# Optimization experiments

Measured on AMD Instinct MI355X. Metric: run time of the kernel, lower is better.

The kernel has to match this reference:

```python
import math
import jax
import jax.numpy as jnp
from jax import lax
import numpy as np

D_MODEL = 1024
BATCH = 32
SEQ = 2048
DEPTH = 2

CHUNK = 64
Q_BLOCK = 128
ROPE_THETA = 10000.0
NORM_EPS = 1e-6

DA_HEADS = 4
DA_QK_DIM = 64
DA_V_DIM = 2 * DA_QK_DIM
DA_WIDTH = DA_HEADS * DA_V_DIM

HG_HEADS = 4
HG_DIM = 128
HG_WIDTH = HG_HEADS * HG_DIM

RW_HEADS = 8
RW_DIM = 64
RW_WIDTH = RW_HEADS * RW_DIM
RW_DECAY_LORA = 64
RW_A_LORA = 64
RW_V_LORA = 32
RW_GATE_LORA = 128
RW_GN_EPS = 64e-5
RW_COLS = (RW_WIDTH, RW_WIDTH, RW_WIDTH, RW_DECAY_LORA, RW_A_LORA, RW_GATE_LORA)
RW_SHIFT_WIDTH = sum(RW_COLS)
RW_SPLIT_IDX = tuple(np.cumsum(RW_COLS)[:-1].tolist())

N_BRANCHES = 3
FFN_HIDDEN = -(-8 * D_MODEL // (3 * 256)) * 256
ADA_WIDTH = 6 * D_MODEL

COL_SIZES = (
    2 * DA_HEADS * DA_QK_DIM, 2 * DA_HEADS * DA_QK_DIM, DA_WIDTH,
    HG_WIDTH, HG_WIDTH, HG_WIDTH, HG_WIDTH,
    RW_SHIFT_WIDTH,
    N_BRANCHES * D_MODEL,
)
IN_COLS = sum(COL_SIZES)
SPLIT_IDX = tuple(np.cumsum(COL_SIZES)[:-1].tolist())


def rms_norm(x, w, eps=NORM_EPS):
    xf = x.astype(jnp.float32)
    y = xf * lax.rsqrt(jnp.mean(xf * xf, axis=-1, keepdims=True) + eps)
    return (y * w.astype(jnp.float32)).astype(x.dtype)


def rope_tables(positions):
    inv_freq = ROPE_THETA ** (-jnp.arange(0, DA_QK_DIM, 2, dtype=jnp.float32) / DA_QK_DIM)
    ang = positions.astype(jnp.float32)[..., None] * inv_freq
    return jnp.cos(ang), jnp.sin(ang)


def apply_rope(x, cos, sin):
    cos = cos[:, :, None, None, :]
    sin = sin[:, :, None, None, :]
    x1, x2 = jnp.split(x, 2, axis=-1)
    return jnp.concatenate([x1 * cos - x2 * sin, x2 * cos + x1 * sin], axis=-1)


def diff_attention(q, k, v, cos, sin, lam_vecs, subln_w, layer_idx):
    Bn, Sn = q.shape[0], q.shape[1]
    q = apply_rope(q.reshape(Bn, Sn, DA_HEADS, 2, DA_QK_DIM).astype(jnp.float32), cos, sin) * (DA_QK_DIM ** -0.5)
    k = apply_rope(k.reshape(Bn, Sn, DA_HEADS, 2, DA_QK_DIM).astype(jnp.float32), cos, sin)
    v = v.reshape(Bn, Sn, DA_HEADS, DA_V_DIM).astype(jnp.float32)
    lam_init = 0.8 - 0.6 * math.exp(-0.3 * layer_idx)
    lv = lam_vecs.astype(jnp.float32)
    lam = jnp.exp(jnp.sum(lv[0] * lv[1])) - jnp.exp(jnp.sum(lv[2] * lv[3])) + lam_init
    outs = []
    for blk in range(Sn // Q_BLOCK):
        start = blk * Q_BLOCK
        end = start + Q_BLOCK
        s = jnp.einsum('bqhme,bkhme->bhmqk', q[:, start:end], k[:, :end])
        q_chunk = (start + jnp.arange(Q_BLOCK)) // CHUNK
        k_chunk = jnp.arange(end) // CHUNK
        allowed = k_chunk[None, :] <= q_chunk[:, None]
        p = jax.nn.softmax(jnp.where(allowed, s, -jnp.inf), axis=-1)
        pd = p[:, :, 0] - lam * p[:, :, 1]
        outs.append(jnp.einsum('bhqk,bkhd->bqhd', pd, v[:, :end]))
    o = jnp.concatenate(outs, axis=1)
    o = rms_norm(o, subln_w) * (1.0 - lam_init)
    return o.reshape(Bn, Sn, DA_WIDTH)


def hgrn2(f_pre, i_in, q_in, g_in, lb, norm_w):
    Bn, Sn = f_pre.shape[0], f_pre.shape[1]
    nc = Sn // CHUNK
    z = f_pre.astype(jnp.float32)
    lb = lb.astype(jnp.float32)
    log_f = jnp.logaddexp(jnp.log(lb), jnp.log1p(-lb) + jax.nn.log_sigmoid(z))
    key = (1.0 - lb) * jax.nn.sigmoid(-z)

    def to_chunks(t):
        return t.astype(jnp.float32).reshape(Bn, nc, CHUNK, HG_HEADS, HG_DIM).transpose(1, 0, 3, 2, 4)

    causal = jnp.tril(jnp.ones((CHUNK, CHUNK), dtype=bool))

    def chunk_step(state, inp):
        qc, kc, vc, lfc = inp
        b = jnp.cumsum(lfc, axis=2)
        rel = jnp.where(causal[:, :, None], b[:, :, :, None, :] - b[:, :, None, :, :], -jnp.inf)
        scores = jnp.einsum('bhqd,bhkd,bhqkd->bhqk', qc, kc, jnp.exp(rel))
        o_intra = jnp.einsum('bhqk,bhkv->bhqv', scores, vc)
        o_inter = jnp.einsum('bhqd,bhdv->bhqv', qc * jnp.exp(b), state)
        b_last = b[:, :, -1:, :]
        new_state = jnp.exp(b_last)[:, :, 0, :, None] * state + jnp.einsum(
            'bhkd,bhkv->bhdv', kc * jnp.exp(b_last - b), vc)
        return new_state, o_intra + o_inter

    s0 = jnp.zeros((Bn, HG_HEADS, HG_DIM, HG_DIM), jnp.float32)
    _, o = lax.scan(chunk_step, s0, (to_chunks(q_in), to_chunks(key), to_chunks(i_in), to_chunks(log_f)))
    o = o.transpose(1, 0, 3, 2, 4).reshape(Bn, Sn, HG_HEADS, HG_DIM)
    g = jax.nn.silu(g_in.astype(jnp.float32)).reshape(Bn, Sn, HG_HEADS, HG_DIM)
    return (rms_norm(o, norm_w) * g).reshape(Bn, Sn, HG_WIDTH)


def rwkv7(u, mu, w0, w2, a0, a2, g2, k_k, k_a, r_k, gn_w, gn_b, v_first, v_res):
    Bn, Sn = u.shape[0], u.shape[1]
    u = u.astype(jnp.float32)
    u_prev = jnp.pad(u, ((0, 0), (1, 0), (0, 0)))[:, :-1]
    u = u + (u_prev - u) * mu
    r, k, v, w_lo, a_lo, g_lo = jnp.split(u, RW_SPLIT_IDX, axis=-1)
    w = -jax.nn.softplus(-(w0 + jnp.tanh(w_lo) @ w2)) - 0.5
    decay = jnp.exp(-jnp.exp(w))
    a = jax.nn.sigmoid(a0 + a_lo @ a2)
    g = jax.nn.sigmoid(g_lo) @ g2
    if v_res is None:
        v_first = v
    else:
        v0, v1, v2 = v_res
        v = v + (v_first - v) * jax.nn.sigmoid(v0 + (v @ v1) @ v2)

    def heads(t):
        return t.reshape(Bn, Sn, RW_HEADS, RW_DIM)

    kk = heads(k * k_k)
    kk = kk * lax.rsqrt(jnp.maximum(jnp.sum(kk * kk, axis=-1, keepdims=True), 1e-24))
    k = k * (1.0 + (a - 1.0) * k_a)
    r_h, k_h, v_h, w_h, a_h = heads(r), heads(k), heads(v), heads(decay), heads(a)

    def step(state, inp):
        r_t, w_t, k_t, v_t, kk_t, a_t = inp
        sa = jnp.einsum('bhvk,bhk->bhv', state, -kk_t)
        state = (state * w_t[:, :, None, :] + sa[..., None] * (kk_t * a_t)[:, :, None, :]
                 + v_t[..., None] * k_t[:, :, None, :])
        return state, jnp.einsum('bhvk,bhk->bhv', state, r_t)

    s0 = jnp.zeros((Bn, RW_HEADS, RW_DIM, RW_DIM), jnp.float32)
    xs = tuple(t.transpose(1, 0, 2, 3) for t in (r_h, w_h, k_h, v_h, kk, a_h))
    _, o = lax.scan(step, s0, xs)
    o = o.transpose(1, 0, 2, 3)
    mean = jnp.mean(o, axis=-1, keepdims=True)
    var = jnp.mean(jnp.square(o - mean), axis=-1, keepdims=True)
    o = (o - mean) * lax.rsqrt(var + RW_GN_EPS) * gn_w.reshape(RW_HEADS, RW_DIM) + gn_b.reshape(RW_HEADS, RW_DIM)
    o = o + jnp.sum(r_h * k_h * r_k, axis=-1, keepdims=True) * v_h
    return o.reshape(Bn, Sn, RW_WIDTH) * g, v_first


def setup_inputs(seed: int = 0) -> dict:
    key = jax.random.key(seed)
    keys = jax.random.split(key, 40)
    counter = [0]

    def nk():
        counter[0] += 1
        return keys[counter[0] - 1]

    def normal(shape, scale):
        return jax.random.normal(nk(), shape, jnp.float32) * scale

    L, D = DEPTH, D_MODEL
    x = normal((BATCH, SEQ, D), 1.0)
    c = normal((BATCH, D), 1.0)
    offset = jax.random.randint(nk(), (BATCH, 1), 0, 1024, dtype=jnp.int32)
    positions = offset + jnp.arange(SEQ, dtype=jnp.int32)[None, :]
    return {
        "x": x,
        "c": c,
        "positions": positions,
        "ada_w": normal((L, D, ADA_WIDTH), 0.5 * D ** -0.5),
        "ada_b": normal((L, ADA_WIDTH), 0.01),
        "norm_mix_w": 1.0 + normal((L, D), 0.05),
        "norm_ffn_w": 1.0 + normal((L, D), 0.05),
        "w_in": normal((L, D, IN_COLS), D ** -0.5),
        "da_lambda": normal((L, 4, DA_QK_DIM), 0.1),
        "da_subln_w": 1.0 + normal((L, DA_V_DIM), 0.05),
        "hg_lb": normal((L, HG_WIDTH), 0.5),
        "hg_norm_w": 1.0 + normal((L, HG_DIM), 0.05),
        "rw_mu": jax.random.uniform(nk(), (L, RW_SHIFT_WIDTH), jnp.float32, 0.0, 1.0),
        "rw_w0": jax.random.uniform(nk(), (L, RW_WIDTH), jnp.float32, -6.0, -1.0),
        "rw_w2": normal((L, RW_DECAY_LORA, RW_WIDTH), RW_DECAY_LORA ** -0.5),
        "rw_a0": normal((L, RW_WIDTH), 0.1),
        "rw_a2": normal((L, RW_A_LORA, RW_WIDTH), RW_A_LORA ** -0.5),
        "rw_g2": normal((L, RW_GATE_LORA, RW_WIDTH), RW_GATE_LORA ** -0.5),
        "rw_k_k": 0.85 + normal((L, RW_WIDTH), 0.05),
        "rw_k_a": 1.0 + normal((L, RW_WIDTH), 0.05),
        "rw_r_k": normal((L, RW_HEADS, RW_DIM), 0.1),
        "rw_gn_w": 1.0 + normal((L, RW_WIDTH), 0.05),
        "rw_gn_b": normal((L, RW_WIDTH), 0.01),
        "rw_v0": normal((L - 1, RW_WIDTH), 0.1),
        "rw_v1": normal((L - 1, RW_WIDTH, RW_V_LORA), RW_WIDTH ** -0.5),
        "rw_v2": normal((L - 1, RW_V_LORA, RW_WIDTH), RW_V_LORA ** -0.5),
        "w_branch_a": normal((L, DA_WIDTH, D), DA_WIDTH ** -0.5),
        "w_branch_b": normal((L, HG_WIDTH, D), HG_WIDTH ** -0.5),
        "w_branch_c": normal((L, RW_WIDTH, D), RW_WIDTH ** -0.5),
        "w_out": normal((L, D, D), D ** -0.5),
        "ffn_w_in": normal((L, D, 2 * FFN_HIDDEN), D ** -0.5),
        "ffn_w_out": normal((L, FFN_HIDDEN, D), FFN_HIDDEN ** -0.5),
        "final_norm_w": 1.0 + normal((D,), 0.05),
    }


def reference(x, c, positions, ada_w, ada_b, norm_mix_w, norm_ffn_w, w_in, da_lambda, da_subln_w,
              hg_lb, hg_norm_w, rw_mu, rw_w0, rw_w2, rw_a0, rw_a2, rw_g2, rw_k_k, rw_k_a, rw_r_k,
              rw_gn_w, rw_gn_b, rw_v0, rw_v1, rw_v2, w_branch_a, w_branch_b, w_branch_c, w_out,
              ffn_w_in, ffn_w_out, final_norm_w):
    dt = x.dtype
    cos, sin = rope_tables(positions)
    lb_all = jnp.cumsum(jax.nn.softmax(hg_lb.astype(jnp.float32), axis=0), axis=0)
    lb_all = lb_all - lb_all[0]
    c_act = jax.nn.silu(c.astype(jnp.float32))
    v_first = None
    for l in range(DEPTH):
        ada = c_act @ ada_w[l].astype(jnp.float32) + ada_b[l].astype(jnp.float32)
        shift1, scale1, gate1, shift2, scale2, gate2 = [t[:, None, :] for t in jnp.split(ada, 6, axis=-1)]

        h = rms_norm(x, norm_mix_w[l]).astype(jnp.float32) * (1.0 + scale1) + shift1
        u = h.astype(dt) @ w_in[l]
        da_q, da_k, da_v, hg_f, hg_i, hg_q, hg_g, rw_u, gates = jnp.split(u, SPLIT_IDX, axis=-1)
        o_a = diff_attention(da_q, da_k, da_v, cos, sin, da_lambda[l], da_subln_w[l], l)
        o_b = hgrn2(hg_f, hg_i, hg_q, hg_g, lb_all[l], hg_norm_w[l])
        v_res = None if l == 0 else (rw_v0[l - 1], rw_v1[l - 1], rw_v2[l - 1])
        o_c, v_first = rwkv7(rw_u, rw_mu[l], rw_w0[l], rw_w2[l], rw_a0[l], rw_a2[l], rw_g2[l],
                             rw_k_k[l], rw_k_a[l], rw_r_k[l], rw_gn_w[l], rw_gn_b[l], v_first, v_res)
        g_a, g_b, g_c = jnp.split(jax.nn.sigmoid(gates.astype(jnp.float32)), N_BRANCHES, axis=-1)
        merged = g_a * (o_a @ w_branch_a[l]) + g_b * (o_b @ w_branch_b[l]) + g_c * (o_c @ w_branch_c[l])
        mix = merged.astype(dt) @ w_out[l]
        x = x + (gate1 * mix).astype(dt)

# ... rest of the reference not shown
```

## Files before the change

### kernel.hip

```cpp
#include <hip/hip_runtime.h>
#include <hip/hip_cooperative_groups.h>
#include <stdint.h>
#include <cstdio>
namespace cg = cooperative_groups;

typedef unsigned short bf16_t;
typedef short bf16x8 __attribute__((ext_vector_type(8)));
typedef float f32x4 __attribute__((ext_vector_type(4)));
typedef float f32x2 __attribute__((ext_vector_type(2)));
#define DEV __device__ __forceinline__
#define PHASE __device__ __forceinline__

#ifndef SINGLE_LAUNCH
#define SINGLE_LAUNCH 1
#endif

constexpr int T_TOK = 65536, DM = 1024, SEQ = 2048, US = 4864, ADAW = 6144, FFH = 2816;
constexpr size_t WIN = 0, WBA = 8650752, WBB = 9175040, WBC = 9699328, WOUT = 10223616, WFI = 11272192,
                 WFO = 17039360, WLAYER = 19922944;
constexpr int SMEM_BYTES = 80896;
constexpr int NPHASE = 20;

struct Params {
  const float* x; const float* c; const int* pos;
// ... 244 lines not shown
  }
}

PHASE void phase_norm(const float* __restrict__ x, const float* __restrict__ w, const float* __restrict__ ada_l,
                    int shift_off, int scale_off, bf16_t* __restrict__ h) {
  const int tid = opaque_tid();
  const int lane = tid & 63, wave = tid >> 6;
  for (int row = blockIdx.x * 4 + wave; row < T_TOK; row += gridDim.x * 4) {
    const float* xr = x + (size_t)row * DM;
    float4 v[4]; float ss = 0.f;
#pragma unroll
    for (int i = 0; i < 4; ++i) { v[i] = *(const float4*)(xr + i * 256 + lane * 4); ss += v[i].x * v[i].x + v[i].y * v[i].y + v[i].z * v[i].z + v[i].w * v[i].w; }
    ss = wave_sum(ss);
    const float rstd = rsqrtf(ss * (1.f / DM) + 1e-6f);
    const float* ad = ada_l + (size_t)(row / SEQ) * ADAW;
#pragma unroll
    for (int i = 0; i < 4; ++i) {
      const int col = i * 256 + lane * 4;
      const float4 ww = *(const float4*)(w + col), sc = *(const float4*)(ad + scale_off + col), sh = *(const float4*)(ad + shift_off + col);
      const float o0 = v[i].x * rstd * ww.x * (1.f + sc.x) + sh.x, o1 = v[i].y * rstd * ww.y * (1.f + sc.y) + sh.y;
      const float o2 = v[i].z * rstd * ww.z * (1.f + sc.z) + sh.z, o3 = v[i].w * rstd * ww.w * (1.f + sc.w) + sh.w;
      *(uint2*)(h + (size_t)row * DM + col) = make_uint2(pack2(o0, o1), pack2(o2, o3));
    }
  }
}

PHASE void phase_final(float* __restrict__ x, const float* __restrict__ w) {
  const int tid = opaque_tid();
  const int lane = tid & 63, wave = tid >> 6;
  for (int row = blockIdx.x * 4 + wave; row < T_TOK; row += gridDim.x * 4) {
    float* xr = x + (size_t)row * DM;
    float4 v[4]; float ss = 0.f;
#pragma unroll
    for (int i = 0; i < 4; ++i) { v[i] = *(const float4*)(xr + i * 256 + lane * 4); ss += v[i].x * v[i].x + v[i].y * v[i].y + v[i].z * v[i].z + v[i].w * v[i].w; }
    ss = wave_sum(ss);
    const float rstd = rsqrtf(ss * (1.f / DM) + 1e-6f);
#pragma unroll
    for (int i = 0; i < 4; ++i) {
      const int col = i * 256 + lane * 4;
      const float4 ww = *(const float4*)(w + col);
      *(float4*)(xr + col) = make_float4(v[i].x * rstd * ww.x, v[i].y * rstd * ww.y, v[i].z * rstd * ww.z, v[i].w * rstd * ww.w);
    }
  }
}

PHASE void phase_gemm_in(const Params& p, int l, char* smem) {
  const bf16_t* Wt = p.wt + (size_t)l * WLAYER + WIN;
  float* Cs = (float*)smem;
  const int tid = opaque_tid();
  for (int it = 0;; ++it) {
    int tm, tn;
    if (!tile_for(it, 256, 42, tm, tn)) break;
    f32x4 acc[8][4];
    gemm_tile256(tid, p.h + (size_t)tm * 256 * DM, DM, Wt + (size_t)tn * 128 * DM, DM, DM, smem, acc);
    const size_t row0 = (size_t)tm * 256;
#pragma unroll
    for (int ps = 0; ps < 2; ++ps) {
      if (ps == 0) stage_half<0>(tid, Cs, acc); else stage_half<1>(tid, Cs, acc);
      __syncthreads();
      if (tn < 8) {
        const float qs = (tn < 4) ? 0.125f : 1.f;
        const int ch = tid & 15, g = ch >> 3, cc = ch & 7;
        if (cc < 4) {
#pragma unroll 1
          for (int i = 0; i < 8; ++i) {
            const int r = (tid >> 4) + i * 16;
            const size_t grow = row0 + RMAP(r, ps);
            const float pos = (float)p.pos[grow];
            const float* c1 = Cs + r * 132 + g * 64 + cc * 8;
            float o1[8], o2[8];
#pragma unroll
            for (int e = 0; e < 8; ++e) {
              const float x1 = c1[e], x2 = c1[32 + e];
              const float inv = exp2f(-(float)(cc * 8 + e) * 0.41524101186092029f);
              float rev = pos * inv * 0.15915494309189535f;
              rev -= rintf(rev);
              const float sn = __builtin_amdgcn_sinf(rev), cs = __builtin_amdgcn_cosf(rev);
              o1[e] = (x1 * cs - x2 * sn) * qs; o2[e] = (x2 * cs + x1 * sn) * qs;
            }
            bf16_t* d = p.u + grow * US + tn * 128 + g * 64 + cc * 8;
            *(uint4*)d = PACK8(o1);
            *(uint4*)(d + 32) = PACK8(o2);
          }
        }
      } else if (tn < 12) {
        const int b = (int)(row0 / SEQ), s0 = (int)(row0 % SEQ), vc0 = (tn - 8) * 128;
        const int rch = tid & 15;
#pragma unroll 1
        for (int i = 0; i < 8; ++i) {
          const int c = (tid >> 4) + i * 16;
          float f[8];
#pragma unroll
          for (int j = 0; j < 8; ++j) f[j] = Cs[(rch * 8 + j) * 132 + c];
          *(uint4*)(p.vT + ((size_t)b * 512 + vc0 + c) * SEQ + s0 + RMAP(rch * 8, ps)) = PACK8(f);
        }
      } else {
        const int ch = tid & 15;
#pragma unroll 1
        for (int i = 0; i < 8; ++i) {
          const int r = (tid >> 4) + i * 16;
          const float4 a = *(const float4*)(Cs + r * 132 + ch * 8), b = *(const float4*)(Cs + r * 132 + ch * 8 + 4);
          *(uint4*)(p.u + (row0 + RMAP(r, ps)) * US + tn * 128 - 512 + ch * 8) = make_uint4(pack2(a.x, a.y), pack2(a.z, a.w), pack2(b.x, b.y), pack2(b.z, b.w));
        }
      }
      __syncthreads();
    }
  }
}

PHASE void phase_vlo(const Params& p, int l, char* smem) {
  float* vs = (float*)smem;
  const int tid = opaque_tid();
  const float* mu = p.rw_mu + (size_t)l * 1792 + 1024;
  const float* v1 = p.rw_v1;
  for (int item = blockIdx.x; item < T_TOK / 32; item += gridDim.x) {
    const size_t tok0 = (size_t)item * 32;
    __syncthreads();
#pragma unroll 1
    for (int i = 0; i < 8; ++i) {
      const int c = tid + i * 256;
      const int t = c >> 6, cc = c & 63;
      const size_t tok = tok0 + t;
      const uint4 cur = *(const uint4*)(p.u + tok * US + 3072 + 1024 + cc * 8);
      uint4 prv = make_uint4(0, 0, 0, 0);
      if ((tok % SEQ) != 0) prv = *(const uint4*)(p.u + (tok - 1) * US + 3072 + 1024 + cc * 8);
      float a[8], b[8];
      UNPACK8(cur, a); UNPACK8(prv, b);
#pragma unroll
      for (int e = 0; e < 8; ++e) vs[t * 512 + cc * 8 + e] = a[e] + (b[e] - a[e]) * mu[cc * 8 + e];
    }
    __syncthreads();
    const int j = tid & 31, tg = tid >> 5;
    float acc[4] = {0.f, 0.f, 0.f, 0.f};
    for (int k0 = 0; k0 < 512; k0 += 16) {
      float w[16];
#pragma unroll
      for (int kk = 0; kk < 16; ++kk) w[kk] = v1[(k0 + kk) * 32 + j];
#pragma unroll
      for (int kk = 0; kk < 16; ++kk)
#pragma unroll
        for (int i = 0; i < 4; ++i) acc[i] += vs[(tg * 4 + i) * 512 + k0 + kk] * w[kk];
    }
#pragma unroll
    for (int i = 0; i < 4; ++i) p.vlo[(tok0 + tg * 4 + i) * 32 + j] = acc[i];
  }
}

PHASE void att_item(const Params& p, int l, int item, char* smem) {
  const int qc = 31 - (item >> 7);
  const int bh = item & 127, b = bh >> 2, h = bh & 3;
  const int tid = opaque_tid(), lane = tid & 63, wave = tid >> 6, fr = lane & 15, fq = lane >> 4;
  const int m = wave >> 1, rh = wave & 1;
  bf16_t* Ks = (bf16_t*)smem;
  bf16_t* Vt = Ks + 2 * 64 * 72;
  bf16_t* Ps = Vt + 128 * 72;
  float* Ox = (float*)smem;
  const size_t tok0 = (size_t)b * SEQ + (size_t)qc * 64;
  const float* lv = p.da_lambda + (size_t)l * 256;
  float d1 = 0.f, d2 = 0.f;
  for (int i = 0; i < 64; ++i) { d1 += lv[i] * lv[64 + i]; d2 += lv[128 + i] * lv[192 + i]; }
  const float lam_init = 0.8f - 0.6f * __expf(-0.3f * (float)l);
  const float lam = __expf(d1) - __expf(d2) + lam_init;

  bf16x8 qf[2][2];
#pragma unroll
  for (int mt = 0; mt < 2; ++mt)
#pragma unroll
    for (int ks = 0; ks < 2; ++ks)
      qf[mt][ks] = *(const bf16x8*)(p.u + (tok0 + rh * 32 + mt * 16 + fr) * US + h * 128 + m * 64 + ks * 32 + fq * 8);
  f32x4 o[2][8];
  float mx[2][4], ls[2][4];
#pragma unroll
  for (int mt = 0; mt < 2; ++mt) {
#pragma unroll
    for (int n = 0; n < 8; ++n) o[mt][n] = (f32x4){0.f, 0.f, 0.f, 0.f};
#pragma unroll
    for (int j = 0; j < 4; ++j) { mx[mt][j] = -1e30f; ls[mt][j] = 0.f; }
  }
  bf16_t* Pw = Ps + wave * 32 * 72;
  for (int kt = 0; kt <= qc; ++kt) {
    __syncthreads();
#pragma unroll
    for (int i = 0; i < 4; ++i) {
      const int c = tid + i * 256;
      const int mm = c >> 9, key = (c >> 3) & 63, cc = c & 7;
      *(uint4*)(Ks + (mm * 64 + key) * 72 + cc * 8) =
          *(const uint4*)(p.u + ((size_t)b * SEQ + kt * 64 + key) * US + 512 + h * 128 + mm * 64 + cc * 8);
    }
#pragma unroll
    for (int i = 0; i < 4; ++i) {
      const int c = tid + i * 256;
      const int dim = c >> 3, cc = c & 7;
      *(uint4*)(Vt + dim * 72 + cc * 8) = *(const uint4*)(p.vT + ((size_t)b * 512 + h * 128 + dim) * SEQ + kt * 64 + cc * 8);
    }
    __syncthreads();
    f32x4 s[2][4];
#pragma unroll
    for (int mt = 0; mt < 2; ++mt)
#pragma unroll
      for (int n = 0; n < 4; ++n) s[mt][n] = (f32x4){0.f, 0.f, 0.f, 0.f};
#pragma unroll
    for (int ks = 0; ks < 2; ++ks)
#pragma unroll
      for (int n = 0; n < 4; ++n) {
        const bf16x8 kf = *(const bf16x8*)(Ks + (m * 64 + n * 16 + fr) * 72 + ks * 32 + fq * 8);
#pragma unroll
        for (int mt = 0; mt < 2; ++mt) s[mt][n] = MFMA(qf[mt][ks], kf, s[mt][n]);
      }
#pragma unroll
    for (int mt = 0; mt < 2; ++mt)
#pragma unroll
      for (int j = 0; j < 4; ++j) {
        float tmax = fmaxf(fmaxf(s[mt][0][j], s[mt][1][j]), fmaxf(s[mt][2][j], s[mt][3][j]));
        tmax = red16_max(tmax);
        const float mnew = fmaxf(mx[mt][j], tmax);
        const float alpha = __expf(mx[mt][j] - mnew);
        float rs = 0.f;
#pragma unroll
        for (int n = 0; n < 4; ++n) {
          const float pv = __expf(s[mt][n][j] - mnew);
          rs += pv;
          Pw[(mt * 16 + fq * 4 + j) * 72 + n * 16 + fr] = f2bf(pv);
        }
        rs = red16_sum(rs);
        ls[mt][j] = ls[mt][j] * alpha + rs;
        mx[mt][j] = mnew;
#pragma unroll
        for (int n = 0; n < 8; ++n) o[mt][n][j] *= alpha;
      }
    __syncthreads();
#pragma unroll
    for (int ks = 0; ks < 2; ++ks) {
      bf16x8 pf[2];
#pragma unroll
      for (int mt = 0; mt < 2; ++mt) pf[mt] = *(const bf16x8*)(Pw + (mt * 16 + fr) * 72 + ks * 32 + fq * 8);
#pragma unroll
      for (int n = 0; n < 8; ++n) {
        const bf16x8 vf = *(const bf16x8*)(Vt + (n * 16 + fr) * 72 + ks * 32 + fq * 8);
#pragma unroll
        for (int mt = 0; mt < 2; ++mt) o[mt][n] = MFMA(pf[mt], vf, o[mt][n]);
      }
    }
  }
  __syncthreads();
#pragma unroll
  for (int mt = 0; mt < 2; ++mt)
#pragma unroll
    for (int j = 0; j < 4; ++j) {
      const float inv = 1.f / ls[mt][j];
#pragma unroll
      for (int n = 0; n < 8; ++n) o[mt][n][j] *= inv;
    }
  if (m == 1) {
#pragma unroll
    for (int mt = 0; mt < 2; ++mt)
#pragma unroll
      for (int n = 0; n < 8; ++n)
#pragma unroll
        for (int j = 0; j < 4; ++j) Ox[(rh * 32 + mt * 16 + fq * 4 + j) * 132 + n * 16 + fr] = o[mt][n][j];
  }
  __syncthreads();
  if (m == 0) {
    const float* sw = p.da_subln_w + (size_t)l * 128;
    float wv[8];
#pragma unroll
    for (int n = 0; n < 8; ++n) wv[n] = sw[n * 16 + fr] * (1.f - lam_init);
#pragma unroll
    for (int mt = 0; mt < 2; ++mt)
#pragma unroll
      for (int j = 0; j < 4; ++j) {
        float ss = 0.f;
        float d[8];
#pragma unroll
        for (int n = 0; n < 8; ++n) {
          d[n] = o[mt][n][j] - lam * Ox[(rh * 32 + mt * 16 + fq * 4 + j) * 132 + n * 16 + fr];
          ss += d[n] * d[n];
        }
        ss = red16_sum(ss);
        const float rstd = rsqrtf(ss * (1.f / 128.f) + 1e-6f);
        bf16_t* dst = p.u + (tok0 + rh * 32 + mt * 16 + fq * 4 + j) * US + h * 128 + fr;
#pragma unroll
        for (int n = 0; n < 8; ++n) dst[n * 16] = f2bf(d[n] * rstd * wv[n]);
      }
  }
  __syncthreads();
}

PHASE void hgrn_item(const Params& p, int l, int item, char* smem) {
  const int b = item >> 2, h = item & 3;
  const int tid = opaque_tid(), lane = tid & 63, wave = tid >> 6, fr = lane & 15, fq = lane >> 4;
  bf16_t* Qs = (bf16_t*)smem;
  bf16_t* Kn = Qs + 32 * 136;
  bf16_t* KT = Kn + 32 * 136;
  bf16_t* VT = KT + 128 * 40;
  bf16_t* Ps = VT + 128 * 40;
  bf16_t* ST = Ps + 32 * 40;
  float* lfb = (float*)ST;
  float* red = (float*)(ST + 128 * 136);
  float* blast = red + 64;
  const int t_ = tid >> 3, d0 = (tid & 7) * 16;
  float lbv[16];
#pragma unroll
  for (int i = 0; i < 16; ++i) {
    const int c = h * 128 + d0 + i;
    lbv[i] = (l == 0) ? 0.f : sigm(p.hg_lb[512 + c] - p.hg_lb[c]);
  }
  f32x4 S[2][8];
#pragma unroll
  for (int mm = 0; mm < 2; ++mm)
#pragma unroll
    for (int n = 0; n < 8; ++n) S[mm][n] = (f32x4){0.f, 0.f, 0.f, 0.f};
  const float* nw = p.hg_norm_w + (size_t)l * 128;

  for (int ch = 0; ch < 64; ++ch) {
    const size_t tok0 = (size_t)b * SEQ + (size_t)ch * 32;
    __syncthreads();
    float qv[16], kv[16];
    {
      const bf16_t* base = p.u + (tok0 + t_) * US + h * 128 + d0;
      float zv[16], iv[16];
      { const uint4 a = *(const uint4*)(base + 1024), c = *(const uint4*)(base + 1024 + 8); float* z0 = zv; float* z1 = zv + 8; UNPACK8(a, z0); UNPACK8(c, z1); }
      { const uint4 a = *(const uint4*)(base + 1536), c = *(const uint4*)(base + 1536 + 8); float* z0 = iv; float* z1 = iv + 8; UNPACK8(a, z0); UNPACK8(c, z1); }
      { const uint4 a = *(const uint4*)(base + 2048), c = *(const uint4*)(base + 2048 + 8); float* z0 = qv; float* z1 = qv + 8; UNPACK8(a, z0); UNPACK8(c, z1); }
#pragma unroll
      for (int i = 0; i < 16; ++i) {
        const float z = zv[i], lb = lbv[i];
        const float ez = __expf(-fabsf(z));
        float lf;
        if (lb > 0.f) {
          const float sg = (z >= 0.f) ? 1.f / (1.f + ez) : ez / (1.f + ez);
          lf = __logf(lb + (1.f - lb) * sg);
        } else {
          lf = -(fmaxf(-z, 0.f) + __logf(1.f + ez));
        }
        const float sgn = (z >= 0.f) ? ez / (1.f + ez) : 1.f / (1.f + ez);
        kv[i] = (1.f - lb) * sgn;
        lfb[t_ * 128 + d0 + i] = lf;
        VT[(d0 + i) * 40 + t_] = f2bf(iv[i]);
      }
    }
    __syncthreads();
    if (tid < 128) {
      float bsum = 0.f;
#pragma unroll 8
      for (int t = 0; t < 32; ++t) { bsum += lfb[t * 128 + tid]; lfb[t * 128 + tid] = bsum; }
      blast[tid] = bsum;
    }
    __syncthreads();
    {
      float qo[16], ko[16];
#pragma unroll
      for (int i = 0; i < 16; ++i) {
        const float bb = lfb[t_ * 128 + d0 + i];
        qo[i] = qv[i] * __expf(bb);
        ko[i] = kv[i] * __expf(fminf(-bb, 80.f));
        KT[(d0 + i) * 40 + t_] = f2bf(ko[i]);
      }
      float* q0 = qo; float* q1 = qo + 8; float* k0 = ko; float* k1 = ko + 8;
      *(uint4*)(Qs + t_ * 136 + d0) = PACK8(q0);
      *(uint4*)(Qs + t_ * 136 + d0 + 8) = PACK8(q1);
      *(uint4*)(Kn + t_ * 136 + d0) = PACK8(k0);
      *(uint4*)(Kn + t_ * 136 + d0 + 8) = PACK8(k1);
    }
    __syncthreads();
#pragma unroll
    for (int mm = 0; mm < 2; ++mm)
#pragma unroll
      for (int n = 0; n < 8; ++n)
        *(uint2*)(ST + (n * 16 + fr) * 136 + wave * 32 + mm * 16 + fq * 4) =
            make_uint2(pack2(S[mm][n][0], S[mm][n][1]), pack2(S[mm][n][2], S[mm][n][3]));
    {
      const int mt = wave >> 1, nt = wave & 1;
      f32x4 sc = (f32x4){0.f, 0.f, 0.f, 0.f};
#pragma unroll
      for (int ks = 0; ks < 4; ++ks) {
        const bf16x8 a = *(const bf16x8*)(Qs + (mt * 16 + fr) * 136 + ks * 32 + fq * 8);
        const bf16x8 bb = *(const bf16x8*)(Kn + (nt * 16 + fr) * 136 + ks * 32 + fq * 8);
        sc = MFMA(a, bb, sc);
      }
#pragma unroll
      for (int j = 0; j < 4; ++j) {
        const int t = mt * 16 + fq * 4 + j, key = nt * 16 + fr;
        Ps[t * 40 + key] = f2bf(key <= t ? sc[j] : 0.f);
      }
    }
    __syncthreads();
    {
      const int mt = wave & 1, nb = (wave >> 1) * 4;
      f32x4 oo[4];
#pragma unroll
      for (int n = 0; n < 4; ++n) oo[n] = (f32x4){0.f, 0.f, 0.f, 0.f};
      {
        const bf16x8 a = *(const bf16x8*)(Ps + (mt * 16 + fr) * 40 + fq * 8);
#pragma unroll
        for (int n = 0; n < 4; ++n) {
          const bf16x8 bb = *(const bf16x8*)(VT + ((nb + n) * 16 + fr) * 40 + fq * 8);
          oo[n] = MFMA(a, bb, oo[n]);
        }
      }
#pragma unroll
      for (int ks = 0; ks < 4; ++ks) {
        const bf16x8 a = *(const bf16x8*)(Qs + (mt * 16 + fr) * 136 + ks * 32 + fq * 8);
#pragma unroll
        for (int n = 0; n < 4; ++n) {
          const bf16x8 bb = *(const bf16x8*)(ST + ((nb + n) * 16 + fr) * 136 + ks * 32 + fq * 8);
          oo[n] = MFMA(a, bb, oo[n]);
        }
      }
#pragma unroll
      for (int j = 0; j < 4; ++j) {
        float ss = 0.f;
#pragma unroll
        for (int n = 0; n < 4; ++n) ss += oo[n][j] * oo[n][j];
        ss = red16_sum(ss);
        if (fr == 0) red[(mt * 16 + fq * 4 + j) * 2 + (wave >> 1)] = ss;
      }
      __syncthreads();
#pragma unroll
      for (int j = 0; j < 4; ++j) {
        const int t = mt * 16 + fq * 4 + j;
        const float rstd = rsqrtf((red[t * 2] + red[t * 2 + 1]) * (1.f / 128.f) + 1e-6f);
        bf16_t* gp = p.u + (tok0 + t) * US + 2560 + h * 128 + nb * 16 + fr;
#pragma unroll
        for (int n = 0; n < 4; ++n) {
          const float g = bf2f(gp[n * 16]);
          gp[n * 16] = f2bf(oo[n][j] * rstd * nw[(nb + n) * 16 + fr] * (g * sigm(g)));
        }
      }
    }
    {
      bf16x8 af[2];
#pragma unroll
      for (int mm = 0; mm < 2; ++mm) af[mm] = *(const bf16x8*)(KT + (wave * 32 + mm * 16 + fr) * 40 + fq * 8);
#pragma unroll
      for (int n = 0; n < 8; ++n) {
        const bf16x8 bb = *(const bf16x8*)(VT + (n * 16 + fr) * 40 + fq * 8);
#pragma unroll
        for (int mm = 0; mm < 2; ++mm) S[mm][n] = MFMA(af[mm], bb, S[mm][n]);
      }
#pragma unroll
      for (int mm = 0; mm < 2; ++mm)
#pragma unroll
        for (int j = 0; j < 4; ++j) {
          const float e = __expf(blast[wave * 32 + mm * 16 + fq * 4 + j]);
#pragma unroll
          for (int n = 0; n < 8; ++n) S[mm][n][j] *= e;
        }
    }
  }
  __syncthreads();
}

DEV uint4 rw_act(const uint4 cur, const uint4 prv, const float* mul8, int mode) {
  const float4 m0 = *(const float4*)(mul8), m1 = *(const float4*)(mul8 + 4);
  const float mm[8] = {m0.x, m0.y, m0.z, m0.w, m1.x, m1.y, m1.z, m1.w};
  float a[8], b[8], o[8];
  UNPACK8(cur, a); UNPACK8(prv, b);
#pragma unroll
  for (int e = 0; e < 8; ++e) {
    float v = a[e] + (b[e] - a[e]) * mm[e];
    if (mode == 1) { const float t = __expf(-2.f * fabsf(v)); const float th = (1.f - t) / (1.f + t); v = (v >= 0.f) ? th : -th; }
    else if (mode == 2) v = sigm(v);
    o[e] = v;
  }
  return PACK8(o);
}
DEV bf16x8 rw_bfrag(const float* W, int k0, int col) {
  float o[8];
#pragma unroll
  for (int e = 0; e < 8; ++e) o[e] = W[(size_t)(k0 + e) * 512 + col];
  return as_frag(PACK8(o));
}

PHASE void rwkv_item(const Params& p, int l, int item, char* smem) {
  const int b = item >> 3, h = item & 7;
  const int tid = opaque_tid(), lane = tid & 63, wave = tid >> 6, fr = lane & 15, fq = lane >> 4;
  float* R = (float*)smem;
  float* K = R + 2048; float* KK = K + 2048; float* W = KK + 2048; float* BB = W + 2048;
  float* V = BB + 2048; float* G = V + 2048; float* O = G + 2048;
  float* cst = O + 2048;
  float* mul = cst + 512;
  bf16_t* rawL = (bf16_t*)smem;
  float* vloL = (float*)(smem + 17424);
  const float* mu = p.rw_mu + (size_t)l * 1792;
  const int hc_n = h * 64 + wave * 16 + fr;
  bf16x8 w2f[2], a2f[2], g2f[4], v2f;
#pragma unroll
  for (int ks = 0; ks < 2; ++ks) {
    w2f[ks] = rw_bfrag(p.rw_w2 + (size_t)l * 64 * 512, ks * 32 + fq * 8, hc_n);
    a2f[ks] = rw_bfrag(p.rw_a2 + (size_t)l * 64 * 512, ks * 32 + fq * 8, hc_n);
  }
#pragma unroll
  for (int ks = 0; ks < 4; ++ks) g2f[ks] = rw_bfrag(p.rw_g2 + (size_t)l * 128 * 512, ks * 32 + fq * 8, hc_n);
  v2f = w2f[0];
  if (l > 0) v2f = rw_bfrag(p.rw_v2, fq * 8, hc_n);
  const float w0c = p.rw_w0[l * 512 + hc_n], a0c = p.rw_a0[l * 512 + hc_n];
  const float v0c = (l > 0) ? p.rw_v0[hc_n] : 0.f;
  const int t_ = tid >> 3, n0 = (tid & 7) * 8;
  __syncthreads();
  if (tid < 64) {
    const int hc = h * 64 + tid;
    cst[tid] = p.rw_k_k[l * 512 + hc]; cst[64 + tid] = p.rw_k_a[l * 512 + hc]; cst[128 + tid] = p.rw_r_k[l * 512 + hc];
    cst[192 + tid] = p.rw_gn_w[l * 512 + hc]; cst[256 + tid] = p.rw_gn_b[l * 512 + hc];
    cst[320 + tid] = mu[hc]; cst[384 + tid] = mu[512 + hc]; cst[448 + tid] = mu[1024 + hc];
  }
  mul[tid] = mu[1536 + tid];
  const float* kkc = cst + n0; const float* kac = cst + 64 + n0; const float* rkc = cst + 128 + n0;
  const float* gnw = cst + 192 + n0; const float* gnb = cst + 256 + n0;
  const float* mur = cst + 320 + n0; const float* muk = cst + 384 + n0; const float* muv = cst + 448 + n0;
  const int kq = lane & 7, row0 = wave * 16 + (lane >> 3), row1 = row0 + 8;
  float S0[8], S1[8];
#pragma unroll
  for (int e = 0; e < 8; ++e) { S0[e] = 0.f; S1[e] = 0.f; }

  uint4 pl0, pl1, pl2, pl3, pl4, pcr, pck, pcv, ppr, ppk, ppv, pvf;
  float4 pvl;
#define RW_PREFETCH(ch_)                                                                                    \
  {                                                                                                         \
    const size_t tk0 = (size_t)b * SEQ + (size_t)(ch_) * 32;                                                 \
    const bf16_t* lb_ = p.u + (tk0 - 1) * US + 3072 + 1536 + (tid & 31) * 8;                                 \
    const int r0_ = tid >> 5;                                                                               \
    pl0 = make_uint4(0, 0, 0, 0); if (!((ch_) == 0 && r0_ == 0)) pl0 = *(const uint4*)(lb_ + (size_t)r0_ * US); \
    pl1 = *(const uint4*)(lb_ + (size_t)(r0_ + 8) * US);                                                     \
    pl2 = *(const uint4*)(lb_ + (size_t)(r0_ + 16) * US);                                                    \
    pl3 = *(const uint4*)(lb_ + (size_t)(r0_ + 24) * US);                                                    \
    pl4 = make_uint4(0, 0, 0, 0); if (tid < 32) pl4 = *(const uint4*)(lb_ + (size_t)32 * US);                \
    const bf16_t* cu_ = p.u + (tk0 + t_) * US + 3072 + h * 64 + n0;                                          \
    pcr = *(const uint4*)cu_; pck = *(const uint4*)(cu_ + 512); pcv = *(const uint4*)(cu_ + 1024);           \
    if ((ch_) == 0 && t_ == 0) { ppr = make_uint4(0, 0, 0, 0); ppk = ppr; ppv = ppr; }                        \
    else { ppr = *(const uint4*)(cu_ - US); ppk = *(const uint4*)(cu_ - US + 512); ppv = *(const uint4*)(cu_ - US + 1024); } \
    if (l > 0) {                                                                                            \
      pvl = *(const float4*)(p.vlo + (tk0 + (tid >> 3)) * 32 + (tid & 7) * 4);                               \
      pvf = *(const uint4*)(p.vfirst + (tk0 + t_) * 512 + h * 64 + n0);                                      \
    } else { pvl = make_float4(0.f, 0.f, 0.f, 0.f); pvf = make_uint4(0, 0, 0, 0); }                          \
  }
  RW_PREFETCH(0)

  for (int ch = 0; ch < 64; ++ch) {
    const size_t tok0 = (size_t)b * SEQ + (size_t)ch * 32;
    __syncthreads();
    {
      const int r0_ = tid >> 5, cc_ = (tid & 31) * 8;
      *(uint4*)(rawL + r0_ * 264 + cc_) = pl0;
      *(uint4*)(rawL + (r0_ + 8) * 264 + cc_) = pl1;
      *(uint4*)(rawL + (r0_ + 16) * 264 + cc_) = pl2;
      *(uint4*)(rawL + (r0_ + 24) * 264 + cc_) = pl3;
      if (tid < 32) *(uint4*)(rawL + 32 * 264 + cc_) = pl4;
      *(float4*)(vloL + (tid >> 3) * 36 + (tid & 7) * 4) = pvl;
    }
    __syncthreads();
    {
      const int cc_ = (tid & 31) * 8, tr = tid >> 5;
      const int mode = (cc_ < 64) ? 1 : ((cc_ < 128) ? 0 : 2);
      uint4 a0, a1, a2, a3;
      a0 = rw_act(*(const uint4*)(rawL + (tr + 1) * 264 + cc_), *(const uint4*)(rawL + tr * 264 + cc_), mul + cc_, mode);
      a1 = rw_act(*(const uint4*)(rawL + (tr + 9) * 264 + cc_), *(const uint4*)(rawL + (tr + 8) * 264 + cc_), mul + cc_, mode);
      a2 = rw_act(*(const uint4*)(rawL + (tr + 17) * 264 + cc_), *(const uint4*)(rawL + (tr + 16) * 264 + cc_), mul + cc_, mode);
      a3 = rw_act(*(const uint4*)(rawL + (tr + 25) * 264 + cc_), *(const uint4*)(rawL + (tr + 24) * 264 + cc_), mul + cc_, mode);
      __syncthreads();
      *(uint4*)(rawL + tr * 264 + cc_) = a0;
      *(uint4*)(rawL + (tr + 8) * 264 + cc_) = a1;
      *(uint4*)(rawL + (tr + 16) * 264 + cc_) = a2;
      *(uint4*)(rawL + (tr + 24) * 264 + cc_) = a3;
    }
    __syncthreads();
#pragma unroll 1
    for (int mt = 0; mt < 2; ++mt) {
      const int row = mt * 16 + fr;
      const bf16_t* ar = rawL + row * 264 + fq * 8;
      f32x4 aw = (f32x4){0.f, 0.f, 0.f, 0.f}, aa = aw, ag = aw, av = aw;
#pragma unroll
      for (int ks = 0; ks < 2; ++ks) {
        aw = MFMA(*(const bf16x8*)(ar + ks * 32), w2f[ks], aw);
        aa = MFMA(*(const bf16x8*)(ar + 64 + ks * 32), a2f[ks], aa);
      }
#pragma unroll
      for (int ks = 0; ks < 4; ++ks) ag = MFMA(*(const bf16x8*)(ar + 128 + ks * 32), g2f[ks], ag);
      if (l > 0) {
        const float4 x0 = *(const float4*)(vloL + row * 36 + fq * 8), x1 = *(const float4*)(vloL + row * 36 + fq * 8 + 4);
        const uint4 pk = make_uint4(pack2(x0.x, x0.y), pack2(x0.z, x0.w), pack2(x1.x, x1.y), pack2(x1.z, x1.w));
        av = MFMA(as_frag(pk), v2f, av);
      }
#pragma unroll
      for (int j = 0; j < 4; ++j) {
        const int t = mt * 16 + fq * 4 + j, n = wave * 16 + fr;
        const float wv = -(w0c + aw[j]);
        const float sp = fmaxf(wv, 0.f) + __logf(1.f + __expf(-fabsf(wv)));
        const float wl = -sp - 0.5f;
        W[t * 64 + n] = __expf(-__expf(wl));
        BB[t * 64 + n] = sigm(a0c + aa[j]);
        G[t * 64 + n] = ag[j];
        if (l > 0) O[t * 64 + n] = sigm(v0c + av[j]);
      }
    }
    __syncthreads();
    {
      const size_t tok = tok0 + t_;
      float cr[8], ck[8], cv[8], pr[8], pk[8], pv[8];
      UNPACK8(pcr, cr); UNPACK8(pck, ck); UNPACK8(pcv, cv);
      UNPACK8(ppr, pr); UNPACK8(ppk, pk); UNPACK8(ppv, pv);
      float kx[8], kkv[8], vs[8], ss = 0.f;
#pragma unroll
      for (int e = 0; e < 8; ++e) {
        R[t_ * 64 + n0 + e] = cr[e] + (pr[e] - cr[e]) * mur[e];
        kx[e] = ck[e] + (pk[e] - ck[e]) * muk[e];
        vs[e] = cv[e] + (pv[e] - cv[e]) * muv[e];
        kkv[e] = kx[e] * kkc[e]; ss += kkv[e] * kkv[e];
      }
      ss = red8_sum(ss);
      const float rn = rsqrtf(fmaxf(ss, 1e-24f));
#pragma unroll
      for (int e = 0; e < 8; ++e) {
        const float a = BB[t_ * 64 + n0 + e];
        const float kn = kkv[e] * rn;
        K[t_ * 64 + n0 + e] = kx[e] * (1.f + (a - 1.f) * kac[e]);
        KK[t_ * 64 + n0 + e] = kn;
        BB[t_ * 64 + n0 + e] = kn * a;
      }
      if (l == 0) {
        *(uint4*)(p.vfirst + tok * 512 + h * 64 + n0) = PACK8(vs);
      } else {
        float vf[8]; UNPACK8(pvf, vf);
#pragma unroll
        for (int e = 0; e < 8; ++e) vs[e] = vs[e] + (vf[e] - vs[e]) * O[t_ * 64 + n0 + e];
      }
#pragma unroll
      for (int e = 0; e < 8; ++e) V[t_ * 64 + n0 + e] = vs[e];
    }
    __syncthreads();
    if (ch + 1 < 64) RW_PREFETCH(ch + 1)
    asm volatile("" ::: "memory");
#pragma unroll 2
    for (int t = 0; t < 32; ++t) {
      const float* base = R + t * 64 + kq * 8;
      const float4 r0 = *(const float4*)(base), r1 = *(const float4*)(base + 4);
      const float4 k0 = *(const float4*)(base + 2048), k1 = *(const float4*)(base + 2048 + 4);
      const float4 q0 = *(const float4*)(base + 4096), q1 = *(const float4*)(base + 4096 + 4);
      const float4 w0 = *(const float4*)(base + 6144), w1 = *(const float4*)(base + 6144 + 4);
      const float4 b0 = *(const float4*)(base + 8192), b1 = *(const float4*)(base + 8192 + 4);
      const float va = V[t * 64 + row0], vb = V[t * 64 + row1];
      const float rr[8] = {r0.x, r0.y, r0.z, r0.w, r1.x, r1.y, r1.z, r1.w};
      const float ww[8] = {w0.x, w0.y, w0.z, w0.w, w1.x, w1.y, w1.z, w1.w};
      const float kk_[8] = {k0.x, k0.y, k0.z, k0.w, k1.x, k1.y, k1.z, k1.w};
      const float qq[8] = {q0.x, q0.y, q0.z, q0.w, q1.x, q1.y, q1.z, q1.w};
      const float bb[8] = {b0.x, b0.y, b0.z, b0.w, b1.x, b1.y, b1.z, b1.w};
      float sa0 = 0.f, sa1 = 0.f;
#pragma unroll
      for (int e = 0; e < 8; ++e) { sa0 += S0[e] * qq[e]; sa1 += S1[e] * qq[e]; }
      sa0 = -red8_sum(sa0); sa1 = -red8_sum(sa1);
      float o0 = 0.f, o1 = 0.f;
#pragma unroll
      for (int e = 0; e < 8; ++e) {
        S0[e] = S0[e] * ww[e] + sa0 * bb[e] + va * kk_[e];
        S1[e] = S1[e] * ww[e] + sa1 * bb[e] + vb * kk_[e];
        o0 += S0[e] * rr[e]; o1 += S1[e] * rr[e];
      }
      o0 = red8_sum(o0); o1 = red8_sum(o1);
      if (kq == 0) { O[t * 64 + row0] = o0; O[t * 64 + row1] = o1; }
    }
    asm volatile("s_waitcnt vmcnt(0)" ::: "memory");
    __syncthreads();
    {
      const size_t tok = tok0 + t_;
      float ov[8], s1 = 0.f, bon = 0.f;
#pragma unroll
      for (int e = 0; e < 8; ++e) {
        ov[e] = O[t_ * 64 + n0 + e]; s1 += ov[e];
        bon += R[t_ * 64 + n0 + e] * K[t_ * 64 + n0 + e] * rkc[e];
      }
      s1 = red8_sum(s1); bon = red8_sum(bon);
      const float mean = s1 * (1.f / 64.f);
      float s2 = 0.f;
#pragma unroll
      for (int e = 0; e < 8; ++e) { const float d = ov[e] - mean; s2 += d * d; }
      s2 = red8_sum(s2);
      const float rstd = rsqrtf(s2 * (1.f / 64.f) + 64e-5f);
      float y[8];
#pragma unroll
      for (int e = 0; e < 8; ++e)
        y[e] = ((ov[e] - mean) * rstd * gnw[e] + gnb[e] + bon * V[t_ * 64 + n0 + e]) * G[t_ * 64 + n0 + e];
      *(uint4*)(p.u + tok * US + 3072 + h * 64 + n0) = PACK8(y);
    }
  }
#undef RW_PREFETCH
  __syncthreads();
}

PHASE void phase_mix(const Params& p, int l, char* smem) {
  int* sitem = (int*)(smem + SMEM_BYTES - 16);
  const int tid0 = opaque_tid();
  while (true) {
    __syncthreads();
    if (tid0 == 0) *sitem = (int)atomicAdd(p.counters + l * 4 + 0, 1u);
    __syncthreads();
    const int item = *sitem;
    if (item >= 256) break;
    rwkv_item(p, l, item, smem);
  }
  while (true) {
    __syncthreads();
    if (tid0 == 0) *sitem = (int)atomicAdd(p.counters + l * 4 + 1, 1u);
    __syncthreads();
    const int item = *sitem;
    if (item >= 128) break;
    hgrn_item(p, l, item, smem);
  }
  while (true) {
    __syncthreads();
    if (tid0 == 0) *sitem = (int)atomicAdd(p.counters + l * 4 + 2, 1u);
    __syncthreads();
    const int item = *sitem;
    if (item >= 4096) break;
    att_item(p, l, item, smem);
  }
}

DEV void gemm_gates(const int tid, const bf16_t* A, const bf16_t* Wg, int tn, char* smem, unsigned (&Gp)[4][6][2]) {
  bf16_t* As = (bf16_t*)smem;
  bf16_t* Bs = As + 3 * 4096;
  const int lane = tid & 63, wave = tid >> 6, wr = wave >> 1, wc = wave & 1;
  const int fr = lane & 15, fq = lane >> 4;
  f32x4 acc[4][6];
#pragma unroll
  for (int m = 0; m < 4; ++m)
#pragma unroll
    for (int n = 0; n < 6; ++n) acc[m][n] = (f32x4){0.f, 0.f, 0.f, 0.f};
  const int nk = DM >> 5;
  const int drow = tid >> 2, dphys = tid & 3, dg = (0 - (tid >> 4)) & 3;
  const int cofs = (dphys ^ dg) * 8;
  const bf16_t* Ap = A + (size_t)drow * DM + cofs;
  const bf16_t* Bp0; const bf16_t* Bp1; const bf16_t* Bp2;
  {
    int r = drow;
    int wcb = r / 96, br = (r % 96) >> 5, c = r & 31;
    c = (r % 96) & 31;
    Bp0 = Wg + (size_t)(5376 + br * 1024 + tn * 64 + wcb * 32 + c) * DM + cofs;
    r = drow + 64; wcb = r / 96; br = (r % 96) >> 5; c = (r % 96) & 31;
    Bp1 = Wg + (size_t)(5376 + br * 1024 + tn * 64 + wcb * 32 + c) * DM + cofs;
    r = drow + 128; wcb = r / 96; br = (r % 96) >> 5; c = (r % 96) & 31;
    Bp2 = Wg + (size_t)(5376 + br * 1024 + tn * 64 + wcb * 32 + c) * DM + cofs;
  }
  const int rofs = (fq ^ ((0 - (fr >> 2)) & 3)) * 8;
#define GG_DMA(st, kk)                                                                                       \
  {                                                                                                          \
    __builtin_amdgcn_global_load_lds((const unsigned*)(Ap + (kk) * 32), (unsigned*)(As + (st) * 4096 + tid * 8), 16, 0, 0);                     \
    __builtin_amdgcn_global_load_lds((const unsigned*)(Ap + (size_t)64 * DM + (kk) * 32), (unsigned*)(As + (st) * 4096 + tid * 8 + 2048), 16, 0, 0); \
    __builtin_amdgcn_global_load_lds((const unsigned*)(Bp0 + (kk) * 32), (unsigned*)(Bs + (st) * 6144 + tid * 8), 16, 0, 0);                    \
    __builtin_amdgcn_global_load_lds((const unsigned*)(Bp1 + (kk) * 32), (unsigned*)(Bs + (st) * 6144 + tid * 8 + 2048), 16, 0, 0);             \
    __builtin_amdgcn_global_load_lds((const unsigned*)(Bp2 + (kk) * 32), (unsigned*)(Bs + (st) * 6144 + tid * 8 + 4096), 16, 0, 0);             \
  }
  GG_DMA(0, 0)
  GG_DMA(1, 1)
  int st = 0;
  for (int kt = 0; kt < nk; ++kt) {
    if (kt + 1 < nk) asm volatile("s_waitcnt vmcnt(5)" ::: "memory");
    else asm volatile("s_waitcnt vmcnt(0)" ::: "memory");
    __builtin_amdgcn_s_barrier();
    asm volatile("" ::: "memory");
    const int s2 = (st >= 1) ? st - 1 : 2;
    const bf16_t* Ab = As + st * 4096 + (wr * 64 + fr) * 32 + rofs;
    const bf16_t* Bb = Bs + st * 6144 + (wc * 96 + fr) * 32 + rofs;
    bf16x8 bfr[6], af[4];
#pragma unroll
    for (int n = 0; n < 6; ++n) bfr[n] = *(const bf16x8*)(Bb + n * 512);
#pragma unroll
    for (int m = 0; m < 4; ++m) af[m] = *(const bf16x8*)(Ab + m * 512);
    if (kt + 2 < nk) GG_DMA(s2, kt + 2)
#pragma unroll
    for (int m = 0; m < 4; ++m)
#pragma unroll
      for (int n = 0; n < 6; ++n) acc[m][n] = MFMA(af[m], bfr[n], acc[m][n]);
    st = (st == 2) ? 0 : st + 1;
  }
#undef GG_DMA
  __syncthreads();
#pragma unroll
  for (int m = 0; m < 4; ++m)
#pragma unroll
    for (int n = 0; n < 6; ++n) {
      Gp[m][n][0] = pack2(sigm(acc[m][n][0]), sigm(acc[m][n][1]));
      Gp[m][n][1] = pack2(sigm(acc[m][n][2]), sigm(acc[m][n][3]));
    }
}

PHASE void phase_merge(const Params& p, int l, char* smem) {
  const bf16_t* Wl = p.wt + (size_t)l * WLAYER;
  float* Cs = (float*)smem;
  const int tid = opaque_tid();
  for (int it = 0;; ++it) {
    int tm, tn;
    if (!tile_for(it, 512, 16, tm, tn)) break;
    const size_t row0 = (size_t)tm * 128;
    unsigned Gp[4][6][2];
    gemm_gates(tid, p.h + row0 * DM, Wl + WIN, tn, smem, Gp);
    f32x4 acc[4][2], M[4][2];
#pragma unroll
    for (int m = 0; m < 4; ++m)
#pragma unroll
      for (int n = 0; n < 2; ++n) M[m][n] = (f32x4){0.f, 0.f, 0.f, 0.f};
#pragma unroll
    for (int br = 0; br < 3; ++br) {
      const int aoff = (br == 0) ? 0 : (br == 1 ? 2560 : 3072);
      const size_t woff = (br == 0) ? WBA : (br == 1 ? WBB : WBC);
      gemm_tile<2>(tid, p.u + row0 * US + aoff, US, Wl + woff + (size_t)(tn * 64) * 512, 512, 512, smem, acc);
#pragma unroll
      for (int m = 0; m < 4; ++m)
#pragma unroll
        for (int n = 0; n < 2; ++n) {
          M[m][n][0] += lo16(Gp[m][2 * br + n][0]) * acc[m][n][0];
          M[m][n][1] += hi16(Gp[m][2 * br + n][0]) * acc[m][n][1];
// ... 225 lines not shown
```

Baseline: 11.55 ms.

## Async-DMA attention K/V tiles with XOR swizzle, packed-f32 RWKV state, register cumsum

The attention loop now fills K and V tiles with global_load_lds direct-to-LDS loads into an XOR-swizzled unpadded layout. The next K tile is prefetched during the PV matmul and V is loaded during QK, replacing synchronous register-staged copies. The RWKV recurrence is rewritten with f32x2 vectors so the compiler can emit packed FMA. The HGRN2 prefix sum now loads the column into registers before scanning. These changes add vmcnt waits and swizzle index math, and depend on the DMA lane-to-LDS mapping matching the swizzled read pattern.

Result: faster. 11.28 ms (-2.4%).

```diff
diff --git a/kernel.hip b/kernel.hip
--- a/kernel.hip
+++ b/kernel.hip
@@ -420,8 +420,8 @@
   const int tid = opaque_tid(), lane = tid & 63, wave = tid >> 6, fr = lane & 15, fq = lane >> 4;
   const int m = wave >> 1, rh = wave & 1;
   bf16_t* Ks = (bf16_t*)smem;
-  bf16_t* Vt = Ks + 2 * 64 * 72;
-  bf16_t* Ps = Vt + 128 * 72;
+  bf16_t* Vt = Ks + 2 * 64 * 64;
+  bf16_t* Ps = Vt + 128 * 64;
   float* Ox = (float*)smem;
   const size_t tok0 = (size_t)b * SEQ + (size_t)qc * 64;
   const float* lv = p.da_lambda + (size_t)l * 256;
@@ -446,22 +446,24 @@
     for (int j = 0; j < 4; ++j) { mx[mt][j] = -1e30f; ls[mt][j] = 0.f; }
   }
   bf16_t* Pw = Ps + wave * 32 * 72;
+  const int drow = tid >> 3, dlog = ((tid & 7) ^ ((tid >> 3) & 7)) * 8;
+  const bf16_t* Kg = p.u + ((size_t)b * SEQ + (drow & 63)) * US + 512 + h * 128 + dlog;
+  const bf16_t* Vg = p.vT + ((size_t)b * 512 + h * 128 + drow) * SEQ + dlog;
+  const int rsw = fr & 7;
+#define ATT_DMA_K(kt_)                                                                                              \
+  _Pragma("unroll") for (int i = 0; i < 4; ++i)                                                                     \
+    __builtin_amdgcn_global_load_lds((const unsigned*)(Kg + ((size_t)(kt_) * 64 + (i & 1) * 32) * US + (i >> 1) * 64), \
+                                     (unsigned*)(Ks + tid * 8 + i * 2048), 16, 0, 0);
+#define ATT_DMA_V(kt_)                                                                                              \
+  _Pragma("unroll") for (int i = 0; i < 4; ++i)                                                                     \
+    __builtin_amdgcn_global_load_lds((const unsigned*)(Vg + (size_t)(i * 32) * SEQ + (kt_) * 64),                  \
+                                     (unsigned*)(Vt + tid * 8 + i * 2048), 16, 0, 0);
+  __syncthreads();
+  ATT_DMA_K(0)
   for (int kt = 0; kt <= qc; ++kt) {
-    __syncthreads();
-#pragma unroll
-    for (int i = 0; i < 4; ++i) {
-      const int c = tid + i * 256;
-      const int mm = c >> 9, key = (c >> 3) & 63, cc = c & 7;
-      *(uint4*)(Ks + (mm * 64 + key) * 72 + cc * 8) =
-          *(const uint4*)(p.u + ((size_t)b * SEQ + kt * 64 + key) * US + 512 + h * 128 + mm * 64 + cc * 8);
-    }
-#pragma unroll
-    for (int i = 0; i < 4; ++i) {
-      const int c = tid + i * 256;
-      const int dim = c >> 3, cc = c & 7;
-      *(uint4*)(Vt + dim * 72 + cc * 8) = *(const uint4*)(p.vT + ((size_t)b * 512 + h * 128 + dim) * SEQ + kt * 64 + cc * 8);
-    }
-    __syncthreads();
+    asm volatile("s_waitcnt vmcnt(0)" ::: "memory");
+    __syncthreads();
+    ATT_DMA_V(kt)
     f32x4 s[2][4];
 #pragma unroll
     for (int mt = 0; mt < 2; ++mt)
@@ -471,7 +473,7 @@
     for (int ks = 0; ks < 2; ++ks)
 #pragma unroll
       for (int n = 0; n < 4; ++n) {
-        const bf16x8 kf = *(const bf16x8*)(Ks + (m * 64 + n * 16 + fr) * 72 + ks * 32 + fq * 8);
+        const bf16x8 kf = *(const bf16x8*)(Ks + (m * 64 + n * 16 + fr) * 64 + (((ks * 4 + fq) ^ rsw) * 8));
 #pragma unroll
         for (int mt = 0; mt < 2; ++mt) s[mt][n] = MFMA(qf[mt][ks], kf, s[mt][n]);
       }
@@ -496,7 +498,9 @@
 #pragma unroll
         for (int n = 0; n < 8; ++n) o[mt][n][j] *= alpha;
       }
-    __syncthreads();
+    asm volatile("s_waitcnt vmcnt(0)" ::: "memory");
+    __syncthreads();
+    if (kt < qc) { ATT_DMA_K(kt + 1) }
 #pragma unroll
     for (int ks = 0; ks < 2; ++ks) {
       bf16x8 pf[2];
@@ -504,12 +508,14 @@
       for (int mt = 0; mt < 2; ++mt) pf[mt] = *(const bf16x8*)(Pw + (mt * 16 + fr) * 72 + ks * 32 + fq * 8);
 #pragma unroll
       for (int n = 0; n < 8; ++n) {
-        const bf16x8 vf = *(const bf16x8*)(Vt + (n * 16 + fr) * 72 + ks * 32 + fq * 8);
+        const bf16x8 vf = *(const bf16x8*)(Vt + (n * 16 + fr) * 64 + (((ks * 4 + fq) ^ rsw) * 8));
 #pragma unroll
         for (int mt = 0; mt < 2; ++mt) o[mt][n] = MFMA(pf[mt], vf, o[mt][n]);
       }
     }
   }
+#undef ATT_DMA_K
+#undef ATT_DMA_V
   __syncthreads();
 #pragma unroll
   for (int mt = 0; mt < 2; ++mt)
@@ -609,9 +615,12 @@
     }
     __syncthreads();
     if (tid < 128) {
+      float v[32];
+#pragma unroll
+      for (int t = 0; t < 32; ++t) v[t] = lfb[t * 128 + tid];
       float bsum = 0.f;
-#pragma unroll 8
-      for (int t = 0; t < 32; ++t) { bsum += lfb[t * 128 + tid]; lfb[t * 128 + tid] = bsum; }
+#pragma unroll
+      for (int t = 0; t < 32; ++t) { bsum += v[t]; lfb[t * 128 + tid] = bsum; }
       blast[tid] = bsum;
     }
     __syncthreads();
@@ -777,9 +786,9 @@
   const float* gnw = cst + 192 + n0; const float* gnb = cst + 256 + n0;
   const float* mur = cst + 320 + n0; const float* muk = cst + 384 + n0; const float* muv = cst + 448 + n0;
   const int kq = lane & 7, row0 = wave * 16 + (lane >> 3), row1 = row0 + 8;
-  float S0[8], S1[8];
-#pragma unroll
-  for (int e = 0; e < 8; ++e) { S0[e] = 0.f; S1[e] = 0.f; }
+  f32x2 S0p[4], S1p[4];
+#pragma unroll
+  for (int e = 0; e < 4; ++e) { S0p[e] = (f32x2){0.f, 0.f}; S1p[e] = (f32x2){0.f, 0.f}; }
 
   uint4 pl0, pl1, pl2, pl3, pl4, pcr, pck, pcv, ppr, ppk, ppv, pvf;
   float4 pvl;
@@ -907,23 +916,25 @@
       const float4 w0 = *(const float4*)(base + 6144), w1 = *(const float4*)(base + 6144 + 4);
       const float4 b0 = *(const float4*)(base + 8192), b1 = *(const float4*)(base + 8192 + 4);
       const float va = V[t * 64 + row0], vb = V[t * 64 + row1];
-      const float rr[8] = {r0.x, r0.y, r0.z, r0.w, r1.x, r1.y, r1.z, r1.w};
-      const float ww[8] = {w0.x, w0.y, w0.z, w0.w, w1.x, w1.y, w1.z, w1.w};
-      const float kk_[8] = {k0.x, k0.y, k0.z, k0.w, k1.x, k1.y, k1.z, k1.w};
-      const float qq[8] = {q0.x, q0.y, q0.z, q0.w, q1.x, q1.y, q1.z, q1.w};
-      const float bb[8] = {b0.x, b0.y, b0.z, b0.w, b1.x, b1.y, b1.z, b1.w};
-      float sa0 = 0.f, sa1 = 0.f;
-#pragma unroll
-      for (int e = 0; e < 8; ++e) { sa0 += S0[e] * qq[e]; sa1 += S1[e] * qq[e]; }
-      sa0 = -red8_sum(sa0); sa1 = -red8_sum(sa1);
-      float o0 = 0.f, o1 = 0.f;
-#pragma unroll
-      for (int e = 0; e < 8; ++e) {
-        S0[e] = S0[e] * ww[e] + sa0 * bb[e] + va * kk_[e];
-        S1[e] = S1[e] * ww[e] + sa1 * bb[e] + vb * kk_[e];
-        o0 += S0[e] * rr[e]; o1 += S1[e] * rr[e];
-      }
-      o0 = red8_sum(o0); o1 = red8_sum(o1);
+      const f32x2 rr[4] = {{r0.x, r0.y}, {r0.z, r0.w}, {r1.x, r1.y}, {r1.z, r1.w}};
+      const f32x2 ww[4] = {{w0.x, w0.y}, {w0.z, w0.w}, {w1.x, w1.y}, {w1.z, w1.w}};
+      const f32x2 kk_[4] = {{k0.x, k0.y}, {k0.z, k0.w}, {k1.x, k1.y}, {k1.z, k1.w}};
+      const f32x2 qq[4] = {{q0.x, q0.y}, {q0.z, q0.w}, {q1.x, q1.y}, {q1.z, q1.w}};
+      const f32x2 bb[4] = {{b0.x, b0.y}, {b0.z, b0.w}, {b1.x, b1.y}, {b1.z, b1.w}};
+      f32x2 a0 = S0p[0] * qq[0], a1 = S1p[0] * qq[0];
+#pragma unroll
+      for (int e = 1; e < 4; ++e) { a0 += S0p[e] * qq[e]; a1 += S1p[e] * qq[e]; }
+      const float sa0 = -red8_sum(a0.x + a0.y), sa1 = -red8_sum(a1.x + a1.y);
+      f32x2 sa0v, sa1v, vav, vbv;
+      sa0v.x = sa0; sa0v.y = sa0; sa1v.x = sa1; sa1v.y = sa1; vav.x = va; vav.y = va; vbv.x = vb; vbv.y = vb;
+      f32x2 o0v = {0.f, 0.f}, o1v = {0.f, 0.f};
+#pragma unroll
+      for (int e = 0; e < 4; ++e) {
+        S0p[e] = S0p[e] * ww[e] + sa0v * bb[e] + vav * kk_[e];
+        S1p[e] = S1p[e] * ww[e] + sa1v * bb[e] + vbv * kk_[e];
+        o0v += S0p[e] * rr[e]; o1v += S1p[e] * rr[e];
+      }
+      const float o0 = red8_sum(o0v.x + o0v.y), o1 = red8_sum(o1v.x + o1v.y);
       if (kq == 0) { O[t * 64 + row0] = o0; O[t * 64 + row1] = o1; }
     }
     asm volatile("s_waitcnt vmcnt(0)" ::: "memory");
```
